# Performance work log

Measured on AMD Instinct MI355X. Metric: run time of the kernel, lower is better.

The kernel has to match this reference:

```python
import math
import jax, jax.numpy as jnp
from jax import lax

D_MODEL = 1024
BATCH = 16
SEQ = 256
DEPTH = 2
DEC_BATCH = 4
DEC_SEQ = 2048
PAST_LEN = 256

GRID_W = 64
HEAD_DIM = 64
GQA_Q_HEADS = 8
GQA_KV_HEADS = 2
MLA_HEADS = 8
MLA_Q_RANK = 384
MLA_KV_RANK = 256
MLA_NOPE = 64
MLA_ROPE = 32
MLA_V = 64
HY_CH = 512
HY_ORDER = 2
HY_BANDS = 8
HY_EMB = 1 + 2 * HY_BANDS
HY_FFN = 64
HY_TARGET = 1e-2
HY_FAST_DECAY_PCT = 0.3
HY_SLOW_DECAY_PCT = 1.5
N_BRANCH = 3
BRANCH_W = 512
FFN_DIM = 2816
ROPE_THETA = 10000.0
Q_BLOCK = 128
EPS = 1e-6
MOD_CHUNKS = 6
SPLIT_SIZES = (GQA_Q_HEADS * HEAD_DIM, GQA_KV_HEADS * HEAD_DIM, GQA_KV_HEADS * HEAD_DIM,
               MLA_Q_RANK, MLA_KV_RANK, MLA_ROPE, 3 * HY_CH, N_BRANCH * D_MODEL)
IN_COLS = sum(SPLIT_SIZES)


def _split_points():
    pts, acc = [], 0
    for s in SPLIT_SIZES[:-1]:
        acc += s
        pts.append(acc)
    return pts


def rms_norm(x, g):
    xf = x.astype(jnp.float32)
    y = xf * lax.rsqrt(jnp.mean(xf * xf, axis=-1, keepdims=True) + EPS)
    return (y * g.astype(jnp.float32)).astype(x.dtype)


def grid_rope(L, rot_dim):
    rows = L // GRID_W
    row = jnp.repeat(jnp.arange(rows, dtype=jnp.float32), GRID_W)
    col = jnp.tile(jnp.arange(GRID_W, dtype=jnp.float32), rows)
    axis_dim = rot_dim // 2
    inv = ROPE_THETA ** (-jnp.arange(0, axis_dim, 2, dtype=jnp.float32) / axis_dim)
    ang = jnp.concatenate([row[:, None] * inv, col[:, None] * inv], axis=-1)
    return jnp.cos(ang), jnp.sin(ang)


def apply_rope(x, rope):
    cos, sin = rope
    shp = x.shape
    xr = x.astype(jnp.float32).reshape(shp[:-1] + (shp[-1] // 2, 2))
    x0, x1 = xr[..., 0], xr[..., 1]
    c = cos[:, None, :]
    s = sin[:, None, :]
    out = jnp.stack([x0 * c - x1 * s, x0 * s + x1 * c], axis=-1).reshape(shp)
    return out.astype(x.dtype)


def blocked_attention(q, k, v, scale):
    B, Lq, H, Dk = q.shape
    Hkv = k.shape[2]
    G = H // Hkv
    Dv = v.shape[-1]
    nb = Lq // Q_BLOCK
    qb = jnp.moveaxis(q.reshape(B, nb, Q_BLOCK, Hkv, G, Dk), 1, 0)

    def one_block(qblk):
        s = jnp.einsum("bqhgd,bkhd->bhgqk", qblk, k, preferred_element_type=jnp.float32) * scale
        p = jax.nn.softmax(s, axis=-1).astype(v.dtype)
        return jnp.einsum("bhgqk,bkhd->bqhgd", p, v)

    o = lax.map(one_block, qb)
    return jnp.moveaxis(o, 0, 1).reshape(B, Lq, H, Dv)


def dwconv3(x, w, b):
    xp = jnp.pad(x, ((0, 0), (1, 1), (0, 0)))
    return xp[:, :-2] * w[0] + xp[:, 1:-1] * w[1] + xp[:, 2:] * w[2] + b


def hyena_filters(L, w1, b1, w2, b2, w3, freq):
    f32 = jnp.float32
    t = jnp.arange(L, dtype=f32)
    tn = t / max(L - 1, 1)
    bands = jnp.linspace(1e-4, HY_BANDS - 1, HY_BANDS, dtype=f32)
    ang = (2.0 * math.pi / L) * t[:, None] * bands[None, :]
    z = jnp.concatenate([tn[:, None], jnp.cos(ang), -jnp.sin(ang)], axis=-1)
    freq = freq.astype(f32)
    h = jnp.sin(freq[0] * (z @ w1.astype(f32) + b1.astype(f32)))
    h = jnp.sin(freq[1] * (h @ w2.astype(f32) + b2.astype(f32)))
    h = (h @ w3.astype(f32)).reshape(L, 2, HY_ORDER, HY_CH)
    min_decay = math.log(HY_TARGET) / HY_FAST_DECAY_PCT
    max_decay = math.log(HY_TARGET) / HY_SLOW_DECAY_PCT
    deltas = jnp.abs(jnp.linspace(min_decay, max_decay, HY_CH, dtype=f32))
    window = jnp.exp(-tn[:, None] * deltas[None, :])
    h = h * window[:, None, None, :]
    fwd = h[:, 0]
    bwd = h[1:, 1]
    l1 = jnp.sum(jnp.abs(fwd), axis=0) + jnp.sum(jnp.abs(bwd), axis=0) + EPS
    fwd = fwd / l1
    bwd = bwd / l1
    kern = jnp.concatenate([fwd, jnp.zeros((1, HY_ORDER, HY_CH), f32), bwd[::-1]], axis=0)
    return jnp.fft.rfft(kern, axis=0)


def long_conv(u, kf):
    L = u.shape[1]
    uf = jnp.fft.rfft(u.astype(jnp.float32), n=2 * L, axis=1)
    return jnp.fft.irfft(uf * kf[None], n=2 * L, axis=1)[:, :L].astype(u.dtype)


def hyena_branch(hy_in, lp):
    L = hy_in.shape[1]
    u = dwconv3(hy_in, lp["hy_short_w"], lp["hy_short_b"])
    v, x1, x2 = jnp.split(u, 3, axis=-1)
    kf = hyena_filters(L, lp["hy_w1"], lp["hy_b1"], lp["hy_w2"], lp["hy_b2"], lp["hy_w3"], lp["hy_freq"])
    z = v
    for n, gate in enumerate((x1, x2)):
        z = gate * (long_conv(z, kf[:, n]) + lp["hy_bias"][n] * z)
    return z


def token_mixers(h, lp, ctx_cache, rope_a, rope_b):
    B, L, _ = h.shape
    proj = h @ lp["w_in"]
    q_a, k_a, v_a, cq, ckv, kpe, hy_in, gates = jnp.split(proj, _split_points(), axis=-1)
    q_a = rms_norm(q_a.reshape(B, L, GQA_Q_HEADS, HEAD_DIM), lp["gqa_q_norm"])
    k_a = rms_norm(k_a.reshape(B, L, GQA_KV_HEADS, HEAD_DIM), lp["gqa_k_norm"])
    v_a = v_a.reshape(B, L, GQA_KV_HEADS, HEAD_DIM)
    cq = rms_norm(cq, lp["mla_q_norm"])
    q_b = (cq @ lp["mla_w_uq"]).reshape(B, L, MLA_HEADS, MLA_NOPE + MLA_ROPE)
    q_nope, q_pe = q_b[..., :MLA_NOPE], q_b[..., MLA_NOPE:]
    ckv = rms_norm(ckv, lp["mla_kv_norm"])
    kpe = kpe[:, :, None, :]
    if ctx_cache is None:
        new_ctx = (k_a, v_a, ckv, kpe[:, :, 0])
        keys_a, vals_a, ckv_all, kpe_all = k_a, v_a, ckv, kpe
    else:
        new_ctx = None
        q_a = apply_rope(q_a, rope_a)
        q_pe = apply_rope(q_pe, rope_b)
        c_k, c_v, c_ckv, c_kpe = ctx_cache
        keys_a = jnp.concatenate([c_k, apply_rope(k_a, rope_a)], axis=1)
        vals_a = jnp.concatenate([c_v, v_a], axis=1)
        ckv_all = jnp.concatenate([c_ckv, ckv], axis=1)
        kpe_all = jnp.concatenate([c_kpe[:, :, None, :], apply_rope(kpe, rope_b)], axis=1)
    o_a = blocked_attention(q_a, keys_a, vals_a, HEAD_DIM ** -0.5).reshape(B, L, BRANCH_W)
    kv = (ckv_all @ lp["mla_w_ukv"]).reshape(B, -1, MLA_HEADS, MLA_NOPE + MLA_V)
    k_b = jnp.concatenate([kv[..., :MLA_NOPE], jnp.broadcast_to(kpe_all, kv.shape[:-1] + (MLA_ROPE,))], axis=-1)
    q_b = jnp.concatenate([q_nope, q_pe], axis=-1)
    o_b = blocked_attention(q_b, k_b, kv[..., MLA_NOPE:], (MLA_NOPE + MLA_ROPE) ** -0.5).reshape(B, L, BRANCH_W)
    o_c = hyena_branch(hy_in, lp)
    branches = jnp.einsum("nblc,ncd->nbld", jnp.stack([o_a, o_b, o_c]), lp["w_branch"])
    g = jax.nn.sigmoid(gates.reshape(B, L, N_BRANCH, D_MODEL))
    merged = jnp.einsum("blnd,nbld->bld", g, branches)
    return merged @ lp["w_out"], new_ctx


def conv_ffn(h, lp):
    u = dwconv3(h @ lp["ffn_up"], lp["ffn_conv_w"], lp["ffn_conv_b"])
    a, g = jnp.split(u, 2, axis=-1)
    return (jax.nn.silu(g) * a) @ lp["ffn_down"]


def trunk_layer(x, cond, lp, ctx_cache, rope_a, rope_b):
    mod = (jax.nn.silu(cond) @ lp["w_mod"] + lp["b_mod"])[:, None, :]
    sh1, sc1, g1, sh2, sc2, g2 = jnp.split(mod, MOD_CHUNKS, axis=-1)
    h = rms_norm(x, lp["norm1"]) * (1 + sc1) + sh1
    o, new_ctx = token_mixers(h, lp, ctx_cache, rope_a, rope_b)
    x = x + g1 * o
    h = rms_norm(x, lp["norm2"]) * (1 + sc2) + sh2
    x = x + g2 * conv_ffn(h, lp)
    return x, new_ctx


def setup_inputs(seed: int = 0) -> dict:
    key = jax.random.key(seed)
    keys = iter(jax.random.split(key, 48))
    f32 = jnp.float32
    D = D_MODEL

    def nrm(shape, scale):
        return jax.random.normal(next(keys), shape, f32) * scale

    def gain(shape):
        return 1.0 + nrm(shape, 0.05)

    return {
        "x_prompt": nrm((BATCH, SEQ, D), 1.0),
        "x_sample": nrm((DEC_BATCH, DEC_SEQ, D), 1.0),
        "cache_gqa_k": nrm((DEC_BATCH, DEPTH, PAST_LEN, GQA_KV_HEADS, HEAD_DIM), 1.0),
        "cache_gqa_v": nrm((DEC_BATCH, DEPTH, PAST_LEN, GQA_KV_HEADS, HEAD_DIM), 1.0),
        "cache_mla_ckv": nrm((DEC_BATCH, DEPTH, PAST_LEN, MLA_KV_RANK), 1.0),
        "cache_mla_kpe": nrm((DEC_BATCH, DEPTH, PAST_LEN, MLA_ROPE), 1.0),
        "c": nrm((DEC_BATCH, D), 1.0),
        "c_ctx": nrm((D,), 1.0),
        "w_mod": nrm((DEPTH, D, MOD_CHUNKS * D), 0.5 * D ** -0.5),
        "b_mod": nrm((DEPTH, MOD_CHUNKS * D), 0.01),
        "norm1": gain((DEPTH, D)),
        "norm2": gain((DEPTH, D)),
        "w_in": nrm((DEPTH, D, IN_COLS), D ** -0.5),
        "gqa_q_norm": gain((DEPTH, HEAD_DIM)),
        "gqa_k_norm": gain((DEPTH, HEAD_DIM)),
        "mla_q_norm": gain((DEPTH, MLA_Q_RANK)),
        "mla_kv_norm": gain((DEPTH, MLA_KV_RANK)),
        "mla_w_uq": nrm((DEPTH, MLA_Q_RANK, MLA_HEADS * (MLA_NOPE + MLA_ROPE)), MLA_Q_RANK ** -0.5),
        "mla_w_ukv": nrm((DEPTH, MLA_KV_RANK, MLA_HEADS * (MLA_NOPE + MLA_V)), MLA_KV_RANK ** -0.5),
        "hy_short_w": nrm((DEPTH, 3, 3 * HY_CH), 3 ** -0.5),
        "hy_short_b": nrm((DEPTH, 3 * HY_CH), 0.02),
        "hy_w1": nrm((DEPTH, HY_EMB, HY_FFN), HY_EMB ** -0.5),
        "hy_b1": nrm((DEPTH, HY_FFN), 0.1),
        "hy_w2": nrm((DEPTH, HY_FFN, HY_FFN), HY_FFN ** -0.5),
        "hy_b2": nrm((DEPTH, HY_FFN), 0.1),
        "hy_w3": nrm((DEPTH, HY_FFN, 2 * HY_ORDER * HY_CH), HY_FFN ** -0.5),
        "hy_freq": gain((DEPTH, 2, HY_FFN)),
        "hy_bias": nrm((DEPTH, HY_ORDER, HY_CH), 0.5),
        "w_branch": nrm((DEPTH, N_BRANCH, BRANCH_W, D), BRANCH_W ** -0.5),
        "w_out": nrm((DEPTH, D, D), D ** -0.5),
        "ffn_up": nrm((DEPTH, D, 2 * FFN_DIM), D ** -0.5),
        "ffn_conv_w": nrm((DEPTH, 3, 2 * FFN_DIM), 3 ** -0.5),
        "ffn_conv_b": nrm((DEPTH, 2 * FFN_DIM), 0.02),
        "ffn_down": nrm((DEPTH, FFN_DIM, D), FFN_DIM ** -0.5),
        "final_norm": gain((D,)),
    }


def reference(x_prompt, x_sample, cache_gqa_k, cache_gqa_v, cache_mla_ckv, cache_mla_kpe, c, c_ctx,
              w_mod, b_mod, norm1, norm2, w_in, gqa_q_norm, gqa_k_norm, mla_q_norm, mla_kv_norm,
              mla_w_uq, mla_w_ukv, hy_short_w, hy_short_b, hy_w1, hy_b1, hy_w2, hy_b2, hy_w3, hy_freq,
              hy_bias, w_branch, w_out, ffn_up, ffn_conv_w, ffn_conv_b, ffn_down, final_norm):
    L_lat = x_sample.shape[1]
    rope_a = grid_rope(L_lat, HEAD_DIM)
    rope_b = grid_rope(L_lat, MLA_ROPE)
    xp = x_prompt
# ... rest of the reference not shown
```

## Files before the change

### kernel.hip

```cpp
#include <hip/hip_runtime.h>
#include <hip/hip_cooperative_groups.h>
#include <cstdio>
#include <cstdint>
namespace cg = cooperative_groups;
namespace pg8 {
#define PG8_LAS __attribute__((address_space(3)))
typedef unsigned short bf16_t;
typedef short bf16x8 __attribute__((ext_vector_type(8)));
typedef float f32x4 __attribute__((ext_vector_type(4)));
typedef unsigned u32x4 __attribute__((ext_vector_type(4)));
constexpr int BM = 256, BK = 64, HALF = 128, HTB = HALF * BK * 2  , STAGE_BYTES = 8 * HTB, NXCD = 8, WGM = 8;

__host__ __device__ __forceinline__ int lds_byte(int r, int c) { const int st = (r >> 4) * 2 + (c >> 5), rr = r & 15, cc = c & 31, ob = rr * 64 + cc * 2; return st * 1024 + (ob ^ (((ob >> 9) & 1) << 5)); }
__host__ __device__ __forceinline__ void stage_rc(int b, int& R, int& C) { const int st = b / 1024, sb = b % 1024, swz = sb ^ (((sb >> 9) & 1) << 5); R = (st >> 1) * 16 + swz / 64; C = (st & 1) * 32 + (swz % 64) / 2; }
__host__ __device__ __forceinline__ int perm32(int rho) { const int n = rho >> 4, i = rho & 15; return 8 * (i >> 2) + 4 * n + (i & 3); }

struct Unit { int pm, pn; };
struct Gemm { const bf16_t* A; const bf16_t* Bt; int M, N, K, lda, ldb; };

struct StaticOrder {
    int nM, nN, nwg, G, c;
    __host__ __device__ void init(int M, int N, int G_, int c_) { nM = M / BM; nN = N / BM; nwg = nM * nN; G = G_; c = c_; }
    __host__ __device__ bool next(int i, Unit& u) const {
        const long L = (long)i * G + c; if (L >= nwg) return false;
// ... 182 lines not shown
#undef PG8_LDB
#undef PG8_MMA
#undef PG8_WAIT_V
#undef PG8_WAIT_L
#undef PG8_BAR
#undef PG8_SCHED
}
}

constexpr int TCTX = 4096, TLAT = 8192, TT = 12288, DM = 1024, NKEYROWS = 13312;
constexpr float EPSN = 1e-6f;
constexpr size_t MiB = 1u << 20;
constexpr size_t WS_MOD = 0, MOD_BYTES = 2 * 5 * 6144 * 4, WS_BAR = 262144, BAR_REGION = 16384, ZERO_BYTES = WS_BAR + 5 * BAR_REGION;
constexpr size_t WS_HID = 1 * MiB;
constexpr size_t WS_WIN = 3 * MiB, WS_WG = 9 * MiB, WS_WUQ = 15 * MiB, WS_WKN = 16 * MiB, WS_WVV = 16 * MiB + 262144, WS_WB = 17 * MiB, WS_WO = 20 * MiB, WS_WUP = 22 * MiB, WS_WDN = 33 * MiB;
constexpr size_t WS_U = 39 * MiB, WS_ACT = 171 * MiB, WS_HBF = 171 * MiB;
constexpr size_t WS_QA = 39 * MiB, WS_KVR = 51 * MiB, WS_CQ = 57 * MiB, WS_CKVR = 69 * MiB, WS_HYR = 75 * MiB, WS_OA = 75 * MiB, WS_OB = 87 * MiB, WS_OC = 99 * MiB;
constexpr size_t WS_UT = 111 * MiB, WS_QB = 147 * MiB, WS_CKVALL = 195 * MiB, WS_KPEALL = 202 * MiB, WS_KNB = 203 * MiB, WS_VTB = 216 * MiB, WS_KA = 229 * MiB, WS_VTA = 233 * MiB;
constexpr size_t WS_S = 111 * MiB, WS_MBF = 135 * MiB, WS_MACC = 195 * MiB, WS_END = 256 * MiB;
constexpr int KA_LAT = 16 * 2 * 256 * 64;
constexpr int UT_LAT = 16 * 1536 * 256;
constexpr int OUT_K = 12582912, OUT_V = 13631488, OUT_CKV = 14680064, OUT_KPE = 16777216;
constexpr int LDS_BYTES = 147456;
constexpr int NPHASE = 24;

#ifndef GAS
#define GAS __attribute__((address_space(1)))
#endif
#define LAS __attribute__((address_space(3)))
typedef unsigned short bf16;
typedef unsigned v4u __attribute__((ext_vector_type(4)));
typedef unsigned v2u __attribute__((ext_vector_type(2)));
typedef float f32x4 __attribute__((ext_vector_type(4)));
typedef float f32x16 __attribute__((ext_vector_type(16)));
typedef short bf16x8 __attribute__((ext_vector_type(8)));
typedef short bf16x4 __attribute__((ext_vector_type(4)));
#define LDS_WAIT() asm volatile("s_waitcnt lgkmcnt(0)" ::: "memory")
__device__ __forceinline__ unsigned f2bf(float f) { unsigned u = __builtin_bit_cast(unsigned, f); return (u + 0x7fffu + ((u >> 16) & 1u)) >> 16; }
__device__ __forceinline__ unsigned pk2(float lo, float hi) { return f2bf(lo) | (f2bf(hi) << 16); }
__device__ __forceinline__ float bflo(unsigned w) { return __uint_as_float(w << 16); }
__device__ __forceinline__ float bfhi(unsigned w) { return __uint_as_float(w & 0xffff0000u); }
__device__ __forceinline__ float bf1(bf16 b) { return __uint_as_float(((unsigned)b) << 16); }
__device__ __forceinline__ void fsincos(float x, float& s, float& c) { float rev = x * 0.15915494309189535f; rev = rev - rintf(rev); s = __builtin_amdgcn_sinf(rev); c = __builtin_amdgcn_cosf(rev); }
__device__ __forceinline__ float fsin(float x) { float rev = x * 0.15915494309189535f; rev = rev - rintf(rev); return __builtin_amdgcn_sinf(rev); }
__device__ __forceinline__ float wave_sum(float v) {
#pragma unroll
    for (int o = 1; o < 64; o <<= 1) v += __shfl_xor(v, o);
    return v;
}
__device__ __forceinline__ void rope2(float& x0, float& x1, float ang) { float s, c; fsincos(ang, s, c); const float a = x0 * c - x1 * s, b = x0 * s + x1 * c; x0 = a; x1 = b; }
#define L2_10000 13.287712379549449f

__device__ __forceinline__ void transpose_item(const float* W, size_t ldw, int k0, int n0, bf16* WT, size_t ldt, int drow0, LAS float* scr, int lane) {
#pragma unroll 8
    for (int i = 0; i < 32; ++i) { const int kk = 2 * i + (lane >> 5); scr[kk * 33 + (lane & 31)] = W[(size_t)(k0 + kk) * ldw + n0 + (lane & 31)]; }
    LDS_WAIT(); asm volatile("" ::: "memory");
    const int c = lane & 7;
#pragma unroll
    for (int j = 0; j < 4; ++j) { const int n = (lane >> 3) + 8 * j; const LAS float* s = scr + (8 * c) * 33 + n;
        v4u o; o.x = pk2(s[0 * 33], s[1 * 33]); o.y = pk2(s[2 * 33], s[3 * 33]); o.z = pk2(s[4 * 33], s[5 * 33]); o.w = pk2(s[6 * 33], s[7 * 33]);
        *(GAS v4u*)(WT + (size_t)(drow0 + n) * ldt + k0 + 8 * c) = o; }
    LDS_WAIT(); asm volatile("" ::: "memory");
}

#define XB_TMO      128
#define XB_XCNT(j)  (256  + 64 * (j))
#define XB_XSUB(j)  (1280 + 64 * (j))
#define XB_XGEN(j)  (2304 + 64 * (j))
#define XB_TOP      3328
#define XB_TOPGEN   3392
#define XCD_BAR_WORDS 3456
#define XB_SPIN_CAP (1u << 18)

__device__ __forceinline__ unsigned xb_ld(unsigned* p)              { return __hip_atomic_load(p, __ATOMIC_RELAXED, __HIP_MEMORY_SCOPE_AGENT); }
__device__ __forceinline__ unsigned xb_add(unsigned* p, unsigned v) { return __hip_atomic_fetch_add(p, v, __ATOMIC_RELAXED, __HIP_MEMORY_SCOPE_AGENT); }
__device__ __forceinline__ unsigned xb_xcc_id() { return (unsigned)__builtin_amdgcn_s_getreg((3 << 11) | 20) & 0xFu; }
#define XB_SPIN(cond, bar) do { unsigned _sp = 0; while (cond) { __builtin_amdgcn_s_sleep(1); \
    if ((++_sp & 255u) == 0u) { if (xb_ld(&(bar)[XB_TMO])) break; if (_sp > XB_SPIN_CAP) { atomicAdd(&(bar)[XB_TMO], 1u); break; } } } } while (0)

struct XcdBarrier {
    unsigned* bar; unsigned x;
    volatile LAS unsigned* st;
};

__device__ __forceinline__ XcdBarrier xcd_barrier_post(unsigned* bar, volatile LAS unsigned* st) {
    XcdBarrier b; b.bar = bar; b.x = xb_xcc_id(); b.st = st;
    if (threadIdx.x == 0) (void)xb_add(&bar[XB_XCNT(b.x)], 1u);
    return b;
}
__device__ __forceinline__ void xcd_barrier_complete(unsigned* bar, unsigned x, unsigned& nloc, unsigned& nx) {
    const unsigned G = gridDim.x * gridDim.y * gridDim.z;
    unsigned sum, cnt, mine, sp = 0u;
    for (;;) {
        sum = 0u; cnt = 0u; mine = 0u;
#pragma unroll
        for (unsigned j = 0; j < 16; ++j) { const unsigned c = xb_ld(&bar[XB_XCNT(j)]); sum += c; cnt += (c > 0u) ? 1u : 0u; mine = (j == x) ? c : mine; }
        if (sum == G) break;
        __builtin_amdgcn_s_sleep(1);
        if ((++sp & 255u) == 0u) { if (xb_ld(&bar[XB_TMO])) break; if (sp > XB_SPIN_CAP) { atomicAdd(&bar[XB_TMO], 1u); break; } }
    }
    nloc = mine > 0u ? mine : 1u; nx = cnt > 0u ? cnt : 1u;
}

__device__ __forceinline__ void xcd_barrier(const XcdBarrier& b) {
    asm volatile("s_waitcnt vmcnt(0)" ::: "memory");
    __syncthreads();
    if (threadIdx.x == 0) {
        unsigned* bar = b.bar;
// ... 146 lines not shown
          for (int j = 0; j < 8; ++j) x[j] = x[j] * rs * gq[d0 + j];
          if (lat) {
#pragma unroll
              for (int k = 0; k < 4; ++k) { const int i = 4 * (lane & 7) + k; const float inv = __builtin_amdgcn_exp2f(-(float)(i & 15) * (L2_10000 / 16.f)); rope2(x[2 * k], x[2 * k + 1], (i < 16 ? grow : gcol) * inv); } }
          *(GAS v4u*)(QA + (size_t)row * 512 + 8 * lane) = (v4u){pk2(x[0], x[1]), pk2(x[2], x[3]), pk2(x[4], x[5]), pk2(x[6], x[7])}; }
        { const v2u w = *(const GAS v2u*)(KVR + (size_t)row * 256 + 4 * lane);
          float x[4] = {bflo(w.x), bfhi(w.x), bflo(w.y), bfhi(w.y)};
          float ss = (x[0] * x[0] + x[1] * x[1]) + (x[2] * x[2] + x[3] * x[3]);
          ss += __shfl_xor(ss, 1); ss += __shfl_xor(ss, 2); ss += __shfl_xor(ss, 4); ss += __shfl_xor(ss, 8);
          const int kvh = (lane >> 4) & 1, d0 = 4 * (lane & 15);
          if (lane < 32) {
              const float rs = rsqrtf(ss * (1.f / 64.f) + EPSN);
#pragma unroll
              for (int j = 0; j < 4; ++j) x[j] = x[j] * rs * gk[d0 + j];
              if (!lat) { *(GAS f32x4*)(outp + OUT_K + ((size_t)(b * 2 + l) * 256 + t) * 128 + kvh * 64 + d0) = (f32x4){x[0], x[1], x[2], x[3]};
                  *(GAS v2u*)(KA + ((size_t)(b * 2 + kvh) * 256 + t) * 64 + d0) = (v2u){pk2(x[0], x[1]), pk2(x[2], x[3])}; }
              else {
#pragma unroll
                  for (int k = 0; k < 2; ++k) { const int i = 2 * (lane & 15) + k; const float inv = __builtin_amdgcn_exp2f(-(float)(i & 15) * (L2_10000 / 16.f)); rope2(x[2 * k], x[2 * k + 1], (i < 16 ? grow : gcol) * inv); }
                  *(GAS v2u*)(KA + KA_LAT + ((size_t)(b * 2 + kvh) * 2304 + 256 + t) * 64 + d0) = (v2u){pk2(x[0], x[1]), pk2(x[2], x[3])}; }
          } else {
              if (!lat) { *(GAS f32x4*)(outp + OUT_V + ((size_t)(b * 2 + l) * 256 + t) * 128 + kvh * 64 + d0) = (f32x4){x[0], x[1], x[2], x[3]};
#pragma unroll
                  for (int j = 0; j < 4; ++j) VTA[((size_t)(b * 2 + kvh) * 64 + d0 + j) * 256 + t] = (bf16)f2bf(x[j]); }
              else {
#pragma unroll
                  for (int j = 0; j < 4; ++j) VTA[KA_LAT + ((size_t)(b * 2 + kvh) * 64 + d0 + j) * 2304 + 256 + t] = (bf16)f2bf(x[j]); }
          } }
        { GAS unsigned* p = (GAS unsigned*)(CQ + (size_t)row * 512 + 6 * lane);
          const unsigned w0 = p[0], w1 = p[1], w2 = p[2];
          float x[6] = {bflo(w0), bfhi(w0), bflo(w1), bfhi(w1), bflo(w2), bfhi(w2)};
          float ss = 0.f;
#pragma unroll
          for (int j = 0; j < 6; ++j) ss += x[j] * x[j];
          const float rs = rsqrtf(wave_sum(ss) * (1.f / 384.f) + EPSN);
#pragma unroll
          for (int j = 0; j < 6; ++j) x[j] = x[j] * rs * gcq[6 * lane + j];
          p[0] = pk2(x[0], x[1]); p[1] = pk2(x[2], x[3]); p[2] = pk2(x[4], x[5]);
          if (lane < 16) { const unsigned w = *(const GAS unsigned*)(CQ + (size_t)row * 512 + 384 + 2 * lane); float y0 = bflo(w), y1 = bfhi(w);
              if (!lat) { outp[OUT_KPE + ((size_t)(b * 2 + l) * 256 + t) * 32 + 2 * lane] = y0; outp[OUT_KPE + ((size_t)(b * 2 + l) * 256 + t) * 32 + 2 * lane + 1] = y1; }
              else { const float inv = __builtin_amdgcn_exp2f(-(float)(lane & 7) * (L2_10000 / 8.f)); rope2(y0, y1, (lane < 8 ? grow : gcol) * inv); }
              *(GAS unsigned*)(KPEALL + (size_t)keyrow * 32 + 2 * lane) = pk2(y0, y1); } }
        { const v2u w = *(const GAS v2u*)(CKVR + (size_t)row * 256 + 4 * lane);
          float x[4] = {bflo(w.x), bfhi(w.x), bflo(w.y), bfhi(w.y)};
          const float ss = (x[0] * x[0] + x[1] * x[1]) + (x[2] * x[2] + x[3] * x[3]);
          const float rs = rsqrtf(wave_sum(ss) * (1.f / 256.f) + EPSN);
#pragma unroll
          for (int j = 0; j < 4; ++j) x[j] = x[j] * rs * gkv[4 * lane + j];
          if (!lat) *(GAS f32x4*)(outp + OUT_CKV + ((size_t)(b * 2 + l) * 256 + t) * 256 + 4 * lane) = (f32x4){x[0], x[1], x[2], x[3]};
          *(GAS v2u*)(CKVALL + (size_t)keyrow * 256 + 4 * lane) = (v2u){pk2(x[0], x[1]), pk2(x[2], x[3])}; }
    }
    LAS float* tile = (LAS float*)lds;
    const GAS float *sw = (const GAS float*)(a.in[19] + (size_t)l * 3 * 1536), *sb = (const GAS float*)(a.in[20] + (size_t)l * 1536);
    for (int it = bid; it < 192 * 24; it += G) {
        const int tb = it / 24, cb = it % 24, row0 = tb * 64;
        const bool lat = row0 >= TCTX; const int L = lat ? 2048 : 256;
        const int b = lat ? (row0 - TCTX) >> 11 : row0 >> 8, t0 = lat ? (row0 - TCTX) & 2047 : row0 & 255;
        { const int rr = tid >> 3, c8 = tid & 7; const v4u w = *(const GAS v4u*)(HYR + (size_t)(row0 + rr) * 1536 + cb * 64 + 8 * c8);
          LAS float* tp = tile + (rr + 1) * 65 + 8 * c8;
          tp[0] = bflo(w.x); tp[1] = bfhi(w.x); tp[2] = bflo(w.y); tp[3] = bfhi(w.y); tp[4] = bflo(w.z); tp[5] = bfhi(w.z); tp[6] = bflo(w.w); tp[7] = bfhi(w.w); }
        if (tid < 16) { const int which = tid >> 3, c8 = tid & 7; const bool ok = which ? (t0 + 64 < L) : (t0 > 0); const int rsrc = which ? row0 + 64 : row0 - 1;
          v4u w = (v4u){0u, 0u, 0u, 0u}; if (ok) w = *(const GAS v4u*)(HYR + (size_t)rsrc * 1536 + cb * 64 + 8 * c8);
          LAS float* tp = tile + (which ? 65 : 0) * 65 + 8 * c8;
          tp[0] = bflo(w.x); tp[1] = bfhi(w.x); tp[2] = bflo(w.y); tp[3] = bfhi(w.y); tp[4] = bflo(w.z); tp[5] = bfhi(w.z); tp[6] = bflo(w.w); tp[7] = bfhi(w.w); }
        __syncthreads();
        { const int c = tid >> 3, tc = tid & 7, cg_ = cb * 64 + c; const float w0 = sw[cg_], w1 = sw[1536 + cg_], w2 = sw[3072 + cg_], bb = sb[cg_];
          float u[8];
#pragma unroll
          for (int k = 0; k < 8; ++k) { const int tr = 8 * tc + k; u[k] = w0 * tile[tr * 65 + c] + w1 * tile[(tr + 1) * 65 + c] + w2 * tile[(tr + 2) * 65 + c] + bb; }
          const size_t base = lat ? (size_t)UT_LAT + ((size_t)b * 1536 + cg_) * 2048 : ((size_t)b * 1536 + cg_) * 256;
          *(GAS v4u*)(UT + base + t0 + 8 * tc) = (v4u){pk2(u[0], u[1]), pk2(u[2], u[3]), pk2(u[4], u[5]), pk2(u[6], u[7])}; }
        __syncthreads();
    }
}

__device__ __forceinline__ void ffnconv_phase(const Args& a, int l, int gt, int NGT) {
    const GAS bf16* U = (const GAS bf16*)(a.ws + WS_U); GAS bf16* ACT = (GAS bf16*)(a.ws + WS_ACT);
    const GAS float *cw = (const GAS float*)(a.in[31] + (size_t)l * 3 * 5632), *cb = (const GAS float*)(a.in[32] + (size_t)l * 5632);
#pragma unroll 1
    for (int idx = gt; idx < 1536 * 352; idx += NGT) {
        const int tb = idx / 352, ch = idx % 352, row0 = tb * 8, c0 = ch * 8;
        const bool lat = row0 >= TCTX; const int t0 = lat ? (row0 - TCTX) & 2047 : row0 & 255, L = lat ? 2048 : 256;
        v4u ra[10], rg[10];
#pragma unroll
        for (int i = 0; i < 10; ++i) { const int t = t0 + i - 1; const bool ok = (t >= 0) && (t < L); const size_t rr = (size_t)(row0 + (ok ? i - 1 : 0)) * 5632 + c0;
            ra[i] = *(const GAS v4u*)(U + rr); rg[i] = *(const GAS v4u*)(U + rr + 2816);
            if (!ok) { ra[i] = (v4u){0u, 0u, 0u, 0u}; rg[i] = (v4u){0u, 0u, 0u, 0u}; } }
        float wa[3][8], wg[3][8], ba[8], bg[8];
#pragma unroll
        for (int j = 0; j < 8; ++j) { ba[j] = cb[c0 + j]; bg[j] = cb[2816 + c0 + j];
#pragma unroll
            for (int k = 0; k < 3; ++k) { wa[k][j] = cw[k * 5632 + c0 + j]; wg[k][j] = cw[k * 5632 + 2816 + c0 + j]; } }
#pragma unroll
        for (int i = 0; i < 8; ++i) {
            float o[8];
#pragma unroll
            for (int j2 = 0; j2 < 4; ++j2) {
                const unsigned a0 = ra[i][j2], a1 = ra[i + 1][j2], a2 = ra[i + 2][j2], g0 = rg[i][j2], g1 = rg[i + 1][j2], g2 = rg[i + 2][j2];
                { const int j = 2 * j2; const float av = wa[0][j] * bflo(a0) + wa[1][j] * bflo(a1) + wa[2][j] * bflo(a2) + ba[j], gv = wg[0][j] * bflo(g0) + wg[1][j] * bflo(g1) + wg[2][j] * bflo(g2) + bg[j]; o[j] = gv / (1.f + __expf(-gv)) * av; }
                { const int j = 2 * j2 + 1; const float av = wa[0][j] * bfhi(a0) + wa[1][j] * bfhi(a1) + wa[2][j] * bfhi(a2) + ba[j], gv = wg[0][j] * bfhi(g0) + wg[1][j] * bfhi(g1) + wg[2][j] * bfhi(g2) + bg[j]; o[j] = gv / (1.f + __expf(-gv)) * av; } }
            *(GAS v4u*)(ACT + (size_t)(row0 + i) * 2816 + c0) = (v4u){pk2(o[0], o[1]), pk2(o[2], o[3]), pk2(o[4], o[5]), pk2(o[6], o[7])};
        }
    }
}
__device__ __forceinline__ unsigned cvtpk(float lo, float hi) { unsigned r; asm("v_cvt_pk_bf16_f32 %0, %1, %2" : "=v"(r) : "v"(lo), "v"(hi)); return r; }
template <int DK>
__device__ __forceinline__ void attn_unit(LAS unsigned char* lds, int tid, const bf16* Qp, int qpitch, const bf16* Kp, int kpitch, const bf16* Kpe, const bf16* Vt, size_t vpitch,
                                          int nkeys, bf16* Op, int opitch, float sl2, bool rope, int pos0) {
    constexpr int NS = DK / 16;
    asm volatile("" : "+v"(tid));
    const int lane = tid & 63, wave = tid >> 6, r = lane & 31, h = lane >> 5;
    bf16x8 qf[NS];
    { const bf16* qrow = Qp + (size_t)(wave * 32 + r) * qpitch;
#pragma unroll
      for (int s = 0; s < NS; ++s) qf[s] = *(const GAS bf16x8*)(qrow + 16 * s + 8 * h);
      if (DK == 96 && rope) { const int t = pos0 + wave * 32 + r; const float grow = (float)(t >> 6), gcol = (float)(t & 63);
#pragma unroll
          for (int sp = 0; sp < 2; ++sp) { bf16x8 v = qf[NS - 2 + sp];
#pragma unroll
              for (int k = 0; k < 4; ++k) { float x0 = bf1((bf16)v[2 * k]), x1 = bf1((bf16)v[2 * k + 1]);
                  const float inv = __builtin_amdgcn_exp2f(-(float)(4 * h + k) * (L2_10000 / 8.f)); rope2(x0, x1, (sp == 0 ? grow : gcol) * inv);
                  v[2 * k] = (short)f2bf(x0); v[2 * k + 1] = (short)f2bf(x1); }
              qf[NS - 2 + sp] = v; } } }
    const int kkey = tid >> 3, kch = tid & 7, pkey = tid >> 2, pch = tid & 3;
// ... 11 lines not shown
    for (int kt = 0; kt < ntile; ++kt) {
        const int buf = kt & 1;
        if (kt + 1 < ntile) ATT_LOAD(kt + 1);
        const LAS unsigned char* kb = lds + buf * 13312; const LAS unsigned char* vb = lds + 26624 + buf * 9216;
        f32x16 s0, s1;
#pragma unroll
        for (int i = 0; i < 16; ++i) { s0[i] = 0.f; s1[i] = 0.f; }
#pragma unroll
        for (int s = 0; s < NS; ++s) {
            const bf16x8 a0 = *(const LAS bf16x8*)(kb + r * 208 + (16 * s + 8 * h) * 2), a1 = *(const LAS bf16x8*)(kb + (32 + r) * 208 + (16 * s + 8 * h) * 2);
            s0 = __builtin_amdgcn_mfma_f32_32x32x16_bf16(a0, qf[s], s0, 0, 0, 0); s1 = __builtin_amdgcn_mfma_f32_32x32x16_bf16(a1, qf[s], s1, 0, 0, 0); }
        float mx = s0[0];
#pragma unroll
        for (int i = 1; i < 16; ++i) mx = fmaxf(mx, s0[i]);
#pragma unroll
        for (int i = 0; i < 16; ++i) mx = fmaxf(mx, s1[i]);
        mx = fmaxf(mx, __shfl_xor(mx, 32));
        const float mnew = fmaxf(mrun, mx), alpha = __builtin_amdgcn_exp2f((mrun - mnew) * sl2), nm = mnew * sl2;
        float sum = 0.f;
#pragma unroll
        for (int i = 0; i < 16; ++i) { s0[i] = __builtin_amdgcn_exp2f(s0[i] * sl2 - nm); s1[i] = __builtin_amdgcn_exp2f(s1[i] * sl2 - nm); sum += s0[i] + s1[i]; }
        lrun = lrun * alpha + sum; mrun = mnew;
#pragma unroll
        for (int i = 0; i < 16; ++i) { o0[i] *= alpha; o1[i] *= alpha; }
#pragma unroll
        for (int sub = 0; sub < 2; ++sub) {
#pragma unroll
            for (int s2 = 0; s2 < 2; ++s2) {
                const v4u pw = (sub == 0) ? (v4u){cvtpk(s0[8 * s2], s0[8 * s2 + 1]), cvtpk(s0[8 * s2 + 2], s0[8 * s2 + 3]), cvtpk(s0[8 * s2 + 4], s0[8 * s2 + 5]), cvtpk(s0[8 * s2 + 6], s0[8 * s2 + 7])}
                                          : (v4u){cvtpk(s1[8 * s2], s1[8 * s2 + 1]), cvtpk(s1[8 * s2 + 2], s1[8 * s2 + 3]), cvtpk(s1[8 * s2 + 4], s1[8 * s2 + 5]), cvtpk(s1[8 * s2 + 6], s1[8 * s2 + 7])};
                const bf16x8 pb = __builtin_bit_cast(bf16x8, pw);
                const int kofs = (32 * sub + 16 * s2 + 4 * h) * 2;
#pragma unroll
                for (int slab = 0; slab < 2; ++slab) {
                    const LAS unsigned char* vp = vb + (32 * slab + r) * 144 + kofs;
                    const bf16x4 lo = *(const LAS bf16x4*)vp, hi = *(const LAS bf16x4*)(vp + 16);
                    const bf16x8 va = (bf16x8){lo[0], lo[1], lo[2], lo[3], hi[0], hi[1], hi[2], hi[3]};
                    if (slab == 0) o0 = __builtin_amdgcn_mfma_f32_32x32x16_bf16(va, pb, o0, 0, 0, 0); else o1 = __builtin_amdgcn_mfma_f32_32x32x16_bf16(va, pb, o1, 0, 0, 0); } } }
        if (kt + 1 < ntile) ATT_WRITE(buf ^ 1);
        __syncthreads();
    }
#undef ATT_LOAD
#undef ATT_WRITE
    const float ltot = lrun + __shfl_xor(lrun, 32), inv = 1.f / ltot;
    bf16* orow = Op + (size_t)(wave * 32 + r) * opitch;
#pragma unroll
    for (int g4 = 0; g4 < 4; ++g4) {
        *(GAS v2u*)(orow + 8 * g4 + 4 * h) = (v2u){pk2(o0[4 * g4] * inv, o0[4 * g4 + 1] * inv), pk2(o0[4 * g4 + 2] * inv, o0[4 * g4 + 3] * inv)};
        *(GAS v2u*)(orow + 32 + 8 * g4 + 4 * h) = (v2u){pk2(o1[4 * g4] * inv, o1[4 * g4 + 1] * inv), pk2(o1[4 * g4 + 2] * inv, o1[4 * g4 + 3] * inv)}; }
}

template <bool LAT>
__device__ __forceinline__ void hyena_unit(const Args& a, int l, int c, LAS unsigned char* lds, int tid) {
    constexpr int L = LAT ? 2048 : 256, NB = LAT ? 4 : 16, NE = L / 16, NCH = L / 4, NW = LAT ? 8 : 4, ASH = LAT ? 2 : 4;
    asm volatile("" : "+v"(tid));
    const int lane = tid & 63, wave = tid >> 6, r = lane & 31, h = lane >> 5;
    const bf16* UT = (const bf16*)(a.ws + WS_UT) + (LAT ? UT_LAT : 0);
    GAS bf16* OC = (GAS bf16*)(a.ws + WS_OC);
    const float* HID = (const float*)(a.ws + WS_HID) + ((size_t)l * 2304 + (LAT ? 256 : 0)) * 64;
    LAS bf16* U = (LAS bf16*)lds; LAS bf16* X = (LAS bf16*)(lds + 16384); LAS float* FT = (LAS float*)(lds + 32768); LAS unsigned char* GC = lds + 65536;
    LAS float* W3 = (LAS float*)(lds + 131200); LAS float* RED = (LAS float*)(lds + 132224);
    for (int q = tid; q < NB * L / 8; q += 512) { const int b = q / (L / 8), off = (q % (L / 8)) * 8;
        *(LAS v4u*)(U + b * L + off) = *(const GAS v4u*)(UT + ((size_t)b * 1536 + c) * L + off);
        *(LAS v4u*)(X + b * L + off) = *(const GAS v4u*)(UT + ((size_t)b * 1536 + 512 + c) * L + off); }
    if (tid < 256) { const int j = tid >> 2, k = tid & 3; W3[k * 64 + j] = a.in[25][((size_t)l * 64 + j) * 2048 + (k >> 1) * 1024 + (k & 1) * 512 + c]; }
    __syncthreads();
#if defined(PROBE_HY) && PROBE_HY == 1
    for (int rep = 0; rep < 2; ++rep)
#endif
    { const float dmin = -15.350567286626973f, dmax = -3.0701134573253945f;
      const float delta = fabsf(dmin + (float)c * ((dmax - dmin) / 511.f));
      float p0 = 0.f, p1 = 0.f;
      for (int t = tid; t < L; t += 512) {
          float s[4] = {0.f, 0.f, 0.f, 0.f};
#pragma unroll 4
          for (int j4 = 0; j4 < 16; ++j4) { const f32x4 hv = *(const GAS f32x4*)(HID + (size_t)t * 64 + 4 * j4);
#pragma unroll
              for (int k = 0; k < 4; ++k) s[k] += hv.x * W3[k * 64 + 4 * j4] + hv.y * W3[k * 64 + 4 * j4 + 1] + hv.z * W3[k * 64 + 4 * j4 + 2] + hv.w * W3[k * 64 + 4 * j4 + 3]; }
          const float win = __expf(-((float)t / (float)(L - 1)) * delta);
#pragma unroll
          for (int k = 0; k < 4; ++k) { s[k] *= win; FT[k * L + t] = s[k]; }
          p0 += fabsf(s[0]) + (t >= 1 ? fabsf(s[2]) : 0.f); p1 += fabsf(s[1]) + (t >= 1 ? fabsf(s[3]) : 0.f); }
      p0 = wave_sum(p0); p1 = wave_sum(p1);
      if (lane == 0) { RED[2 * wave] = p0; RED[2 * wave + 1] = p1; } }
    __syncthreads();
    const int col = 32 * wave + r, ca = col >> ASH, cbat = col & (NB - 1);
    const int a_lo = (32 * wave) >> ASH, a_hi = (32 * wave + 31) >> ASH;
    const int rowbase = LAT ? TCTX + cbat * 2048 : cbat * 256;
#pragma unroll 1
    for (int n = 0; n < 2; ++n) {
        float l1s = 0.f;
#pragma unroll
        for (int w = 0; w < 8; ++w) l1s += RED[2 * w + n];
        const float invl1 = 1.f / (l1s + EPSN);
#if defined(PROBE_HY) && PROBE_HY == 4
        for (int rep = 0; rep < 2; ++rep)
#endif
        for (int q = tid; q < 8 * NCH; q += 512) { const int k = q & 7, y = q >> 3, m0 = L - (8 * y + k);
            float v[8];
#pragma unroll
            for (int j = 0; j < 8; ++j) { const int m = m0 - j; float t = 0.f; if (m >= 0 && m < L) t = FT[n * L + m]; else if (m < 0 && m > -L) t = FT[(2 + n) * L - m]; v[j] = t * invl1; }
            *(LAS v4u*)(GC + (k * 513 + y) * 16) = (v4u){cvtpk(v[0], v[1]), cvtpk(v[2], v[3]), cvtpk(v[4], v[5]), cvtpk(v[6], v[7])}; }
        __syncthreads();
        f32x16 acc, acc1;
#if defined(PROBE_HY) && PROBE_HY == 3
        for (int rep = 0; rep < 2; ++rep) {
#endif
#pragma unroll
        for (int i = 0; i < 16; ++i) { acc[i] = 0.f; acc1[i] = 0.f; }
        if (wave < NW) {
            const int lam_lo = 2 * a_lo - (NE - 1), lam_hi = 2 * a_hi;
            const int xs0 = 8 * h - r + L;
            const LAS unsigned char* ap = GC + ((xs0 & 7) * 513 + (xs0 >> 3) - 2 * lam_lo) * 16;
            const LAS unsigned char* bp = (const LAS unsigned char*)(U + cbat * L + 8 * h);
            int e = 2 * ca - lam_lo;
            const bf16x8 zero8 = (bf16x8){0, 0, 0, 0, 0, 0, 0, 0};
            bf16x8 a0 = *(const LAS bf16x8*)ap, b0 = (e >= 0 && e < NE) ? *(const LAS bf16x8*)(bp + 32 * e) : zero8;
            bf16x8 a1 = *(const LAS bf16x8*)(ap - 32), b1 = (e - 1 >= 0 && e - 1 < NE) ? *(const LAS bf16x8*)(bp + 32 * (e - 1)) : zero8;
            for (int lam = lam_lo; lam <= lam_hi; lam += 2) {
                ap -= 64; e -= 2;
                const bool more = lam + 2 <= lam_hi;
                const LAS unsigned char* apn = more ? ap : ap + 64;
                const bf16x8 na0 = *(const LAS bf16x8*)apn, na1 = *(const LAS bf16x8*)(apn - 32);
                const bf16x8 nb0 = (more && e >= 0 && e < NE) ? *(const LAS bf16x8*)(bp + 32 * e) : zero8;
                const bf16x8 nb1 = (more && e - 1 >= 0 && e - 1 < NE) ? *(const LAS bf16x8*)(bp + 32 * (e - 1)) : zero8;
                acc = __builtin_amdgcn_mfma_f32_32x32x16_bf16(a0, b0, acc, 0, 0, 0);
                acc1 = __builtin_amdgcn_mfma_f32_32x32x16_bf16(a1, b1, acc1, 0, 0, 0);
                a0 = na0; a1 = na1; b0 = nb0; b1 = nb1;
            }
#pragma unroll
            for (int i = 0; i < 16; ++i) acc[i] += acc1[i];
        }
#if defined(PROBE_HY) && PROBE_HY == 3
        asm volatile("" :: "v"(acc[0]), "v"(acc[5]));
        }
#endif
        const float bias = a.in[27][((size_t)l * 2 + n) * 512 + c];
        float z[16];
        if (wave < NW) {
#pragma unroll
            for (int g4 = 0; g4 < 4; ++g4) { const int t0 = 32 * ca + 8 * g4 + 4 * h;
                const v2u uw = *(const LAS v2u*)(U + cbat * L + t0), xw = *(const LAS v2u*)(X + cbat * L + t0);
                const float uv[4] = {bflo(uw.x), bfhi(uw.x), bflo(uw.y), bfhi(uw.y)}, xv[4] = {bflo(xw.x), bfhi(xw.x), bflo(xw.y), bfhi(xw.y)};
#pragma unroll
                for (int k = 0; k < 4; ++k) z[4 * g4 + k] = xv[k] * (acc[4 * g4 + k] + bias * uv[k]); }
        }
        __syncthreads();
        if (n == 0) {
            if (wave < NW) {
#pragma unroll
                for (int g4 = 0; g4 < 4; ++g4) *(LAS v2u*)(U + cbat * L + 32 * ca + 8 * g4 + 4 * h) = (v2u){pk2(z[4 * g4], z[4 * g4 + 1]), pk2(z[4 * g4 + 2], z[4 * g4 + 3])}; }
            for (int q = tid; q < NB * L / 8; q += 512) { const int b = q / (L / 8), off = (q % (L / 8)) * 8;
                *(LAS v4u*)(X + b * L + off) = *(const GAS v4u*)(UT + ((size_t)b * 1536 + 1024 + c) * L + off); }
        } else if (wave < NW) {
#if defined(PROBE_HY) && PROBE_HY == 2
            for (int rep = 0; rep < 2; ++rep)
#endif
#pragma unroll
            for (int g4 = 0; g4 < 4; ++g4)
#pragma unroll
                for (int k = 0; k < 4; ++k) OC[(size_t)(rowbase + 32 * ca + 8 * g4 + 4 * h + k) * 512 + c] = (bf16)f2bf(z[4 * g4 + k]);
        }
    }
    __syncthreads();
}
#ifndef PHMASK
#define PHMASK 0x1fff
#endif
#define PH_ON(k) (((PHMASK) >> (k)) & 1)
template <class T> __device__ __forceinline__ T* asglobal(T* p) { return (T*)(GAS T*)p; }
__global__ void __launch_bounds__(512, 2) mega_fwd(Args a) {
    extern __shared__ __attribute__((aligned(16))) unsigned char lds_raw[];
    LAS unsigned char* lds = (LAS unsigned char*)lds_raw;
    cg::grid_group grid = cg::this_grid();
    const int bid = blockIdx.x;
    using pg8::Gemm; using pg8::StaticOrder;
    const int ph_lo = a.ph_lo, ph_hi = a.ph_hi;
    volatile LAS unsigned* MISC = (volatile LAS unsigned*)(lds + LDS_BYTES - 64);
    if (threadIdx.x < 16) MISC[threadIdx.x] = 0u;
    __syncthreads();
    if (ph_hi > NPHASE) { __syncthreads(); grid.sync(); }
    XcdBarrier bar = xcd_barrier_post((unsigned*)(a.ws + WS_BAR + (size_t)a.li * BAR_REGION), MISC);
#pragma unroll 1
    for (int ph = ph_lo; ph < ph_hi; ++ph) {
        int tid = threadIdx.x; asm volatile("" : "+v"(tid));
        int G = gridDim.x; asm volatile("" : "+s"(G)); const int NGW = G * 8, NGT = G * 512;
        unsigned char* ws = a.ws; asm volatile("" : "+s"(ws));
#if defined(__HIP_DEVICE_COMPILE__)
#define ASSUME_GLOBAL(p) __builtin_assume(!__builtin_amdgcn_is_shared((const void*)(p)) && !__builtin_amdgcn_is_private((const void*)(p)))
#else
#define ASSUME_GLOBAL(p) ((void)0)
#endif
        ASSUME_GLOBAL(ws); ASSUME_GLOBAL(a.ws); ASSUME_GLOBAL(a.out);
#pragma unroll
        for (int i = 0; i < 35; ++i) ASSUME_GLOBAL(a.in[i]);
        const int lane = tid & 63, wave = __builtin_amdgcn_readfirstlane(tid >> 6), gw = bid * 8 + wave, gt = bid * 512 + tid;
        const int l = (ph >= 1 && ph < 23) ? (ph - 1) / 11 : 0, sub = (ph >= 1 && ph < 23) ? (ph - 1) % 11 : -1;
        float* mod = (float*)(ws + WS_MOD) + (size_t)l * 5 * 6144;
        if (PH_ON(11) && ph == 0) { p0_mod_hid(a, lds, bid, G, tid, gw, NGW, lane); wconv_phase(a, 0, lds, gw, NGW, gt, NGT, wave, lane); }
        else if (PH_ON(12) && ph == 23) { norm_phase(a, 0, 2, false, gw, NGW, lane); }
        else if (PH_ON(0) && sub == 0) { if (l == 1) wconv_phase(a, 1, lds, gw, NGW, gt, NGT, wave, lane); norm_phase(a, l, 0, l == 0, gw, NGW, lane); }
        else if (PH_ON(1) && sub == 1) {
            Gemm g{(const bf16*)(ws + WS_HBF), (const bf16*)(ws + WS_WIN), TT, 3072, 1024, 1024, 1024}; StaticOrder S; S.init(TT, 3072, G, bid);
            pg8::EpiSeg E{(bf16*)(ws + WS_QA), (bf16*)(ws + WS_KVR), (bf16*)(ws + WS_CQ), (bf16*)(ws + WS_CKVR), (bf16*)(ws + WS_HYR)};
// ... 112 lines not shown
```

Measured before the change: 2.261 ms.

## Zero-pad Hyena LDS buffer, enlarge short-conv tiles, batch transpose loads

The Hyena long-conv MFMA loop now reads its input from a zero-padded LDS buffer with margins. This removes the per-iteration bounds checks and select logic on the B operand, and the LDS layout offsets and GC stride are shifted to fit the padding. The short depthwise conv tile grows from 64x64 to 128x128 with four batched global loads per thread, which cuts the number of loop iterations and barriers. The weight transpose issues all 32 global loads before any LDS stores so more memory requests are in flight. The cost is higher LDS use and more register pressure.

```diff
diff --git a/kernel.hip b/kernel.hip
--- a/kernel.hip
+++ b/kernel.hip
@@ -258,8 +258,11 @@
 #define L2_10000 13.287712379549449f
 
 __device__ __forceinline__ void transpose_item(const float* W, size_t ldw, int k0, int n0, bf16* WT, size_t ldt, int drow0, LAS float* scr, int lane) {
-#pragma unroll 8
-    for (int i = 0; i < 32; ++i) { const int kk = 2 * i + (lane >> 5); scr[kk * 33 + (lane & 31)] = W[(size_t)(k0 + kk) * ldw + n0 + (lane & 31)]; }
+    float wv[32];
+#pragma unroll
+    for (int i = 0; i < 32; ++i) wv[i] = ((const GAS float*)W)[(size_t)(k0 + 2 * i + (lane >> 5)) * ldw + n0 + (lane & 31)];
+#pragma unroll
+    for (int i = 0; i < 32; ++i) scr[(2 * i + (lane >> 5)) * 33 + (lane & 31)] = wv[i];
     LDS_WAIT(); asm volatile("" ::: "memory");
     const int c = lane & 7;
 #pragma unroll
@@ -512,24 +515,29 @@
     }
     LAS float* tile = (LAS float*)lds;
     const GAS float *sw = (const GAS float*)(a.in[19] + (size_t)l * 3 * 1536), *sb = (const GAS float*)(a.in[20] + (size_t)l * 1536);
-    for (int it = bid; it < 192 * 24; it += G) {
-        const int tb = it / 24, cb = it % 24, row0 = tb * 64;
+    for (int it = bid; it < 96 * 12; it += G) {
+        const int tb = it / 12, cb = it % 12, row0 = tb * 128;
         const bool lat = row0 >= TCTX; const int L = lat ? 2048 : 256;
         const int b = lat ? (row0 - TCTX) >> 11 : row0 >> 8, t0 = lat ? (row0 - TCTX) & 2047 : row0 & 255;
-        { const int rr = tid >> 3, c8 = tid & 7; const v4u w = *(const GAS v4u*)(HYR + (size_t)(row0 + rr) * 1536 + cb * 64 + 8 * c8);
-          LAS float* tp = tile + (rr + 1) * 65 + 8 * c8;
-          tp[0] = bflo(w.x); tp[1] = bfhi(w.x); tp[2] = bflo(w.y); tp[3] = bfhi(w.y); tp[4] = bflo(w.z); tp[5] = bfhi(w.z); tp[6] = bflo(w.w); tp[7] = bfhi(w.w); }
-        if (tid < 16) { const int which = tid >> 3, c8 = tid & 7; const bool ok = which ? (t0 + 64 < L) : (t0 > 0); const int rsrc = which ? row0 + 64 : row0 - 1;
-          v4u w = (v4u){0u, 0u, 0u, 0u}; if (ok) w = *(const GAS v4u*)(HYR + (size_t)rsrc * 1536 + cb * 64 + 8 * c8);
-          LAS float* tp = tile + (which ? 65 : 0) * 65 + 8 * c8;
-          tp[0] = bflo(w.x); tp[1] = bfhi(w.x); tp[2] = bflo(w.y); tp[3] = bfhi(w.y); tp[4] = bflo(w.z); tp[5] = bfhi(w.z); tp[6] = bflo(w.w); tp[7] = bfhi(w.w); }
+        v4u w[4], wh = (v4u){0u, 0u, 0u, 0u};
+        { const int rr = tid >> 4, c8 = tid & 15;
+#pragma unroll
+          for (int q = 0; q < 4; ++q) w[q] = *(const GAS v4u*)(HYR + (size_t)(row0 + rr + 32 * q) * 1536 + cb * 128 + 8 * c8);
+          if (tid < 32) { const int which = tid >> 4; const bool ok = which ? (t0 + 128 < L) : (t0 > 0); const int rsrc = which ? row0 + 128 : row0 - 1;
+              if (ok) wh = *(const GAS v4u*)(HYR + (size_t)rsrc * 1536 + cb * 128 + 8 * c8); }
+#pragma unroll
+          for (int q = 0; q < 4; ++q) { LAS float* tp = tile + (rr + 32 * q + 1) * 129 + 8 * c8;
+              tp[0] = bflo(w[q].x); tp[1] = bfhi(w[q].x); tp[2] = bflo(w[q].y); tp[3] = bfhi(w[q].y); tp[4] = bflo(w[q].z); tp[5] = bfhi(w[q].z); tp[6] = bflo(w[q].w); tp[7] = bfhi(w[q].w); }
+          if (tid < 32) { LAS float* tp = tile + ((tid >> 4) ? 129 : 0) * 129 + 8 * c8;
+              tp[0] = bflo(wh.x); tp[1] = bfhi(wh.x); tp[2] = bflo(wh.y); tp[3] = bfhi(wh.y); tp[4] = bflo(wh.z); tp[5] = bfhi(wh.z); tp[6] = bflo(wh.w); tp[7] = bfhi(wh.w); } }
         __syncthreads();
-        { const int c = tid >> 3, tc = tid & 7, cg_ = cb * 64 + c; const float w0 = sw[cg_], w1 = sw[1536 + cg_], w2 = sw[3072 + cg_], bb = sb[cg_];
-          float u[8];
-#pragma unroll
-          for (int k = 0; k < 8; ++k) { const int tr = 8 * tc + k; u[k] = w0 * tile[tr * 65 + c] + w1 * tile[(tr + 1) * 65 + c] + w2 * tile[(tr + 2) * 65 + c] + bb; }
+        { const int c = tid >> 2, tc = tid & 3, cg_ = cb * 128 + c; const float w0 = sw[cg_], w1 = sw[1536 + cg_], w2 = sw[3072 + cg_], bb = sb[cg_];
           const size_t base = lat ? (size_t)UT_LAT + ((size_t)b * 1536 + cg_) * 2048 : ((size_t)b * 1536 + cg_) * 256;
-          *(GAS v4u*)(UT + base + t0 + 8 * tc) = (v4u){pk2(u[0], u[1]), pk2(u[2], u[3]), pk2(u[4], u[5]), pk2(u[6], u[7])}; }
+#pragma unroll
+          for (int q = 0; q < 4; ++q) { float u[8];
+#pragma unroll
+              for (int k = 0; k < 8; ++k) { const int tr = 32 * tc + 8 * q + k; u[k] = w0 * tile[tr * 129 + c] + w1 * tile[(tr + 1) * 129 + c] + w2 * tile[(tr + 2) * 129 + c] + bb; }
+              *(GAS v4u*)(UT + base + t0 + 32 * tc + 8 * q) = (v4u){pk2(u[0], u[1]), pk2(u[2], u[3]), pk2(u[4], u[5]), pk2(u[6], u[7])}; } }
         __syncthreads();
     }
 }
@@ -647,17 +655,19 @@
 
 template <bool LAT>
 __device__ __forceinline__ void hyena_unit(const Args& a, int l, int c, LAS unsigned char* lds, int tid) {
-    constexpr int L = LAT ? 2048 : 256, NB = LAT ? 4 : 16, NE = L / 16, NCH = L / 4, NW = LAT ? 8 : 4, ASH = LAT ? 2 : 4;
+    constexpr int L = LAT ? 2048 : 256, NB = LAT ? 4 : 16, NE = L / 16, NCH = L / 4, NW = LAT ? 8 : 4, ASH = LAT ? 2 : 4, MG = LAT ? 224 : 32  , UP = L + 2 * MG + 8  , GS = 514  ;
     asm volatile("" : "+v"(tid));
     const int lane = tid & 63, wave = tid >> 6, r = lane & 31, h = lane >> 5;
     const bf16* UT = (const bf16*)(a.ws + WS_UT) + (LAT ? UT_LAT : 0);
     GAS bf16* OC = (GAS bf16*)(a.ws + WS_OC);
     const float* HID = (const float*)(a.ws + WS_HID) + ((size_t)l * 2304 + (LAT ? 256 : 0)) * 64;
-    LAS bf16* U = (LAS bf16*)lds; LAS bf16* X = (LAS bf16*)(lds + 16384); LAS float* FT = (LAS float*)(lds + 32768); LAS unsigned char* GC = lds + 65536;
-    LAS float* W3 = (LAS float*)(lds + 131200); LAS float* RED = (LAS float*)(lds + 132224);
+    LAS bf16* U = (LAS bf16*)lds; LAS bf16* X = (LAS bf16*)(lds + 20096); LAS float* FT = (LAS float*)(lds + 36480); LAS unsigned char* GC = lds + 69248;
+    LAS float* W3 = (LAS float*)(lds + 135040); LAS float* RED = (LAS float*)(lds + 136064);
     for (int q = tid; q < NB * L / 8; q += 512) { const int b = q / (L / 8), off = (q % (L / 8)) * 8;
-        *(LAS v4u*)(U + b * L + off) = *(const GAS v4u*)(UT + ((size_t)b * 1536 + c) * L + off);
+        *(LAS v4u*)(U + b * UP + MG + off) = *(const GAS v4u*)(UT + ((size_t)b * 1536 + c) * L + off);
         *(LAS v4u*)(X + b * L + off) = *(const GAS v4u*)(UT + ((size_t)b * 1536 + 512 + c) * L + off); }
+    for (int q = tid; q < NB * 2 * MG / 8; q += 512) { const int b = q / (2 * MG / 8), o = q % (2 * MG / 8); const int off = (o < MG / 8) ? 8 * o : MG + L + 8 * (o - MG / 8);
+        *(LAS v4u*)(U + b * UP + off) = (v4u){0u, 0u, 0u, 0u}; }
     if (tid < 256) { const int j = tid >> 2, k = tid & 3; W3[k * 64 + j] = a.in[25][((size_t)l * 64 + j) * 2048 + (k >> 1) * 1024 + (k & 1) * 512 + c]; }
     __syncthreads();
 #if defined(PROBE_HY) && PROBE_HY == 1
@@ -695,7 +705,7 @@
             float v[8];
 #pragma unroll
             for (int j = 0; j < 8; ++j) { const int m = m0 - j; float t = 0.f; if (m >= 0 && m < L) t = FT[n * L + m]; else if (m < 0 && m > -L) t = FT[(2 + n) * L - m]; v[j] = t * invl1; }
-            *(LAS v4u*)(GC + (k * 513 + y) * 16) = (v4u){cvtpk(v[0], v[1]), cvtpk(v[2], v[3]), cvtpk(v[4], v[5]), cvtpk(v[6], v[7])}; }
+            *(LAS v4u*)(GC + (k * GS + y) * 16) = (v4u){cvtpk(v[0], v[1]), cvtpk(v[2], v[3]), cvtpk(v[4], v[5]), cvtpk(v[6], v[7])}; }
         __syncthreads();
         f32x16 acc, acc1;
 #if defined(PROBE_HY) && PROBE_HY == 3
@@ -706,19 +716,13 @@
         if (wave < NW) {
             const int lam_lo = 2 * a_lo - (NE - 1), lam_hi = 2 * a_hi;
             const int xs0 = 8 * h - r + L;
-            const LAS unsigned char* ap = GC + ((xs0 & 7) * 513 + (xs0 >> 3) - 2 * lam_lo) * 16;
-            const LAS unsigned char* bp = (const LAS unsigned char*)(U + cbat * L + 8 * h);
-            int e = 2 * ca - lam_lo;
-            const bf16x8 zero8 = (bf16x8){0, 0, 0, 0, 0, 0, 0, 0};
-            bf16x8 a0 = *(const LAS bf16x8*)ap, b0 = (e >= 0 && e < NE) ? *(const LAS bf16x8*)(bp + 32 * e) : zero8;
-            bf16x8 a1 = *(const LAS bf16x8*)(ap - 32), b1 = (e - 1 >= 0 && e - 1 < NE) ? *(const LAS bf16x8*)(bp + 32 * (e - 1)) : zero8;
+            const LAS unsigned char* ap = GC + ((xs0 & 7) * GS + (xs0 >> 3) - 2 * lam_lo) * 16;
+            const LAS unsigned char* bp = (const LAS unsigned char*)(U + cbat * UP + MG + 8 * h) + 32 * (2 * ca - lam_lo);
+            bf16x8 a0 = *(const LAS bf16x8*)ap, b0 = *(const LAS bf16x8*)bp, a1 = *(const LAS bf16x8*)(ap - 32), b1 = *(const LAS bf16x8*)(bp - 32);
             for (int lam = lam_lo; lam <= lam_hi; lam += 2) {
-                ap -= 64; e -= 2;
                 const bool more = lam + 2 <= lam_hi;
-                const LAS unsigned char* apn = more ? ap : ap + 64;
-                const bf16x8 na0 = *(const LAS bf16x8*)apn, na1 = *(const LAS bf16x8*)(apn - 32);
-                const bf16x8 nb0 = (more && e >= 0 && e < NE) ? *(const LAS bf16x8*)(bp + 32 * e) : zero8;
-                const bf16x8 nb1 = (more && e - 1 >= 0 && e - 1 < NE) ? *(const LAS bf16x8*)(bp + 32 * (e - 1)) : zero8;
+                if (more) { ap -= 64; bp -= 64; }
+                const bf16x8 na0 = *(const LAS bf16x8*)ap, na1 = *(const LAS bf16x8*)(ap - 32), nb0 = *(const LAS bf16x8*)bp, nb1 = *(const LAS bf16x8*)(bp - 32);
                 acc = __builtin_amdgcn_mfma_f32_32x32x16_bf16(a0, b0, acc, 0, 0, 0);
                 acc1 = __builtin_amdgcn_mfma_f32_32x32x16_bf16(a1, b1, acc1, 0, 0, 0);
                 a0 = na0; a1 = na1; b0 = nb0; b1 = nb1;
@@ -735,7 +739,7 @@
         if (wave < NW) {
 #pragma unroll
             for (int g4 = 0; g4 < 4; ++g4) { const int t0 = 32 * ca + 8 * g4 + 4 * h;
-                const v2u uw = *(const LAS v2u*)(U + cbat * L + t0), xw = *(const LAS v2u*)(X + cbat * L + t0);
+                const v2u uw = *(const LAS v2u*)(U + cbat * UP + MG + t0), xw = *(const LAS v2u*)(X + cbat * L + t0);
                 const float uv[4] = {bflo(uw.x), bfhi(uw.x), bflo(uw.y), bfhi(uw.y)}, xv[4] = {bflo(xw.x), bfhi(xw.x), bflo(xw.y), bfhi(xw.y)};
 #pragma unroll
                 for (int k = 0; k < 4; ++k) z[4 * g4 + k] = xv[k] * (acc[4 * g4 + k] + bias * uv[k]); }
@@ -744,7 +748,7 @@
         if (n == 0) {
             if (wave < NW) {
 #pragma unroll
-                for (int g4 = 0; g4 < 4; ++g4) *(LAS v2u*)(U + cbat * L + 32 * ca + 8 * g4 + 4 * h) = (v2u){pk2(z[4 * g4], z[4 * g4 + 1]), pk2(z[4 * g4 + 2], z[4 * g4 + 3])}; }
+                for (int g4 = 0; g4 < 4; ++g4) *(LAS v2u*)(U + cbat * UP + MG + 32 * ca + 8 * g4 + 4 * h) = (v2u){pk2(z[4 * g4], z[4 * g4 + 1]), pk2(z[4 * g4 + 2], z[4 * g4 + 3])}; }
             for (int q = tid; q < NB * L / 8; q += 512) { const int b = q / (L / 8), off = (q % (L / 8)) * 8;
                 *(LAS v4u*)(X + b * L + off) = *(const GAS v4u*)(UT + ((size_t)b * 1536 + 1024 + c) * L + off); }
         } else if (wave < NW) {
```

After: 2.175 ms. -3.8%, faster.
